# Kernel tuning notes

Hardware: AMD Instinct MI355X
Metric: run time of the kernel (lower is better)

## Reference

```python
"""One inference step of a hybrid decoder trunk (1 layer) for a prompt group and a sample group
sharing the same weights.

Layer (pre-RMSNorm, plain residual adds):
  xn = RMSNorm(h)
  z  = xn @ w_in  (single combined projection; columns partitioned among head groups)
      [ q (8x128) | k (8x128) | v (8x128) | g (1024) | u (1024) | vg (1024) ]
  retention head group (8 heads): rotary q/k, multi-scale decay gamma_h = 1 - 2^(-5-h),
      chunkwise-recurrent form (chunk 128), per-head RMS group norm, swish(g) gate -> 1024 ch
  chunk spatial-gating head group (8 groups x 128 ch): u*(W_s[g] vn + b[g]) inside 128-aligned chunks,
      W_s masked lower-triangular (diagonal included), vn = LayerNorm(gelu(vg)) -> 1024 ch
  h = h + concat(ret, gmlp) @ w_o
  ConvFFN: a = RMSNorm(h) @ w_up (2*D_FF), causal depthwise conv width 3 over positions,
      split -> silu(gate) * up -> @ w_down ; h = h + ffn
  per-layer embedding: h = h + (p[i] @ w_ple_proj) * sigmoid(RMSNorm(h) @ w_ple_gate)
Final RMSNorm.

Inputs:
  x_prompt (BATCH, SEQ, D_MODEL), x_sample (DEC_BATCH, DEC_SEQ, D_MODEL)
  p_prompt (DEPTH, BATCH, SEQ, 256), p_sample (DEPTH, DEC_BATCH, DEC_SEQ, 256)
  state_ret  (DEPTH, DEC_BATCH, RET_HEADS, RET_DK, RET_DV)  retention recurrent matrix state
  state_conv (DEPTH, DEC_BATCH, CONV_W-1, 2*D_FF)          last 2 up-projected rows of the ConvFFN
  weights with leading DEPTH axis, g_final (D_MODEL,)
Outputs (tuple):
  y_prompt          (BATCH, SEQ, D_MODEL)
  y_sample          (DEC_BATCH, DEC_SEQ, D_MODEL)
  ret_state_prompt  (DEPTH, BATCH, RET_HEADS, RET_DK, RET_DV)
  conv_state_prompt (DEPTH, BATCH, CONV_W-1, 2*D_FF)
  ret_state_sample  (DEPTH, DEC_BATCH, RET_HEADS, RET_DK, RET_DV)
  conv_state_sample (DEPTH, DEC_BATCH, CONV_W-1, 2*D_FF)
  gm_v_sample       (DEPTH, DEC_BATCH, DEC_SEQ, GM_WIDTH)  normalised v rows of the new chunk
"""
import math
import jax, jax.numpy as jnp
from jax import lax

D_MODEL = 2048
BATCH = 4
SEQ = 2048
DEPTH = 1
DEC_BATCH = 128
DEC_SEQ = 1
PAST_LEN = 16384

RET_HEADS = 8
RET_DK = 128
RET_DV = 128
RET_QK = RET_HEADS * RET_DK
RET_WIDTH = RET_HEADS * RET_DV
RET_CHUNK = 128
GM_GROUPS = 8
GM_GROUP_DIM = 128
GM_WIDTH = GM_GROUPS * GM_GROUP_DIM
GM_CHUNK = 128
MIX_WIDTH = RET_WIDTH + GM_WIDTH
IN_COLS = 2 * RET_QK + 2 * RET_WIDTH + 2 * GM_WIDTH
D_FF = 5632
CONV_W = 3
PLE_DIM = 256
ROPE_THETA = 10000.0
EPS = 1e-6


_SPLITS = [RET_QK, 2 * RET_QK, 2 * RET_QK + RET_WIDTH, 2 * RET_QK + 2 * RET_WIDTH,
           2 * RET_QK + 2 * RET_WIDTH + GM_WIDTH]


def _rmsnorm(x, g):
    x32 = x.astype(jnp.float32)
    y = x32 * lax.rsqrt(jnp.mean(x32 * x32, axis=-1, keepdims=True) + EPS)
    return (y * g.astype(jnp.float32)).astype(x.dtype)


def _layernorm(x, g, b):
    x32 = x.astype(jnp.float32)
    mu = jnp.mean(x32, axis=-1, keepdims=True)
    xc = x32 - mu
    y = xc * lax.rsqrt(jnp.mean(xc * xc, axis=-1, keepdims=True) + EPS)
    return (y * g.astype(jnp.float32) + b.astype(jnp.float32)).astype(x.dtype)


def _rope(x, pos):
    dh = x.shape[-1]
    half = dh // 2
    inv = ROPE_THETA ** (-jnp.arange(0, dh, 2, dtype=jnp.float32) / dh)
    ang = pos.astype(jnp.float32)[:, None] * inv[None, :]
    cos = jnp.cos(ang)[None, :, None, :]
    sin = jnp.sin(ang)[None, :, None, :]
    x1, x2 = x[..., :half], x[..., half:]
    return jnp.concatenate([x1 * cos - x2 * sin, x2 * cos + x1 * sin], axis=-1)


def _ret_chunk_len(L):
    if L % RET_CHUNK == 0:
        return RET_CHUNK
    if L < RET_CHUNK:
        return L
    return math.gcd(L, RET_CHUNK)


def _retention(q, k, v, S0):
    """Chunkwise-recurrent retention, exactly equal to S_t = gamma S_{t-1} + k_t v_t^T, o_t = q_t S_t.
    q, k: (B, L, H, DK) f32; v: (B, L, H, DV) f32; S0: (B, H, DK, DV) f32."""
    B, L, H, _ = q.shape
    c = _ret_chunk_len(L)
    n = L // c
    log_g = jnp.log1p(-jnp.exp2(-5.0 - jnp.arange(H, dtype=jnp.float32)))
    idx = jnp.arange(c, dtype=jnp.float32)
    diff = idx[:, None] - idx[None, :]
    dmask = jnp.where(diff >= 0, jnp.exp(log_g[:, None, None] * jnp.maximum(diff, 0.0)), 0.0)
    q_dec = jnp.exp(log_g[:, None] * (idx + 1.0))[..., None]
    k_dec = jnp.exp(log_g[:, None] * (c - 1.0 - idx))[..., None]
    c_dec = jnp.exp(log_g * c)[:, None, None]

    def to_chunks(t):
        return t.reshape(B, n, c, H, t.shape[-1]).transpose(1, 0, 3, 2, 4)

    def step(S, xs):
        qc, kc, vc = xs
        sc = jnp.einsum('bhid,bhjd->bhij', qc, kc) * dmask
        o = (jnp.einsum('bhij,bhje->bhie', sc, vc)
             + jnp.einsum('bhid,bhde->bhie', qc * q_dec, S))
        S = S * c_dec + jnp.einsum('bhjd,bhje->bhde', kc * k_dec, vc)
        return S, o

    S, o = lax.scan(step, S0, (to_chunks(q), to_chunks(k), to_chunks(v)))
    o = o.transpose(1, 0, 3, 2, 4).reshape(B, L, H, -1)
    return o, S


def _chunk_spatial(vn, ws, bs):
    """Per-group causal position mixing inside 128-aligned chunks.
    vn: (B, L, GM_WIDTH); ws: (G, C, C); bs: (G, C). Position within chunk = t mod C."""
    B, L, C = vn.shape
    c = L if L <= GM_CHUNK else GM_CHUNK
    Lp = -(-L // c) * c
    if Lp != L:
        vn = jnp.pad(vn, ((0, 0), (0, Lp - L), (0, 0)))
    n = Lp // c
    vr = vn.reshape(B, n, c, GM_GROUPS, GM_GROUP_DIM)
    mask = jnp.tril(jnp.ones((c, c), dtype=bool))
    wm = jnp.where(mask[None], ws[:, :c, :c], 0.0).astype(vn.dtype)
    out = jnp.einsum('gts,bnsgd->bntgd', wm, vr) + bs[:, :c].T.astype(vn.dtype)[None, None, :, :, None]
    return out.reshape(B, Lp, C)[:, :L]


def _layer(h, p, pos, S0, conv_buf, g_attn, w_in, gm_ln_g, gm_ln_b, gm_ws, gm_bs, w_o,
           g_ffn, w_up, conv_w, conv_b, w_down, g_ple, w_ple_gate, w_ple_proj):
    B, L, _ = h.shape
    dt = h.dtype
    xn = _rmsnorm(h, g_attn)
    z = xn @ w_in
    q, k, v, g, u, vg = jnp.split(z, _SPLITS, axis=-1)
    q = _rope(q.reshape(B, L, RET_HEADS, RET_DK).astype(jnp.float32), pos)
    k = _rope(k.reshape(B, L, RET_HEADS, RET_DK).astype(jnp.float32), pos) * (RET_DK ** -0.5)
    v = v.reshape(B, L, RET_HEADS, RET_DV).astype(jnp.float32)
    o, S_new = _retention(q, k, v, S0.astype(jnp.float32))
    o = o * lax.rsqrt(jnp.mean(o * o, axis=-1, keepdims=True) + EPS)
    ret_out = o.reshape(B, L, RET_WIDTH).astype(dt) * jax.nn.silu(g)
    u = jax.nn.gelu(u)
    vn = _layernorm(jax.nn.gelu(vg), gm_ln_g, gm_ln_b)
    gm_out = u * _chunk_spatial(vn, gm_ws, gm_bs)
    h = h + jnp.concatenate([ret_out, gm_out], axis=-1) @ w_o
    a = _rmsnorm(h, g_ffn) @ w_up
    a_ext = jnp.concatenate([conv_buf.astype(dt), a], axis=1)
    ac = (a_ext[:, 0:L] * conv_w[0] + a_ext[:, 1:L + 1] * conv_w[1]
          + a_ext[:, 2:L + 2] * conv_w[2] + conv_b)
    gate, up = jnp.split(ac, 2, axis=-1)
    h = h + (jax.nn.silu(gate) * up) @ w_down
    conv_new = a_ext[:, -(CONV_W - 1):]
    h = h + (p.astype(dt) @ w_ple_proj) * jax.nn.sigmoid(_rmsnorm(h, g_ple) @ w_ple_gate)
    return h, S_new, conv_new, vn


def setup_inputs(seed: int = 0) -> dict:
    key = jax.random.key(seed)
    ks = jax.random.split(key, 24)
    f32 = jnp.float32
    nrm = lambda k, shp, s: jax.random.normal(k, shp, f32) * s
    return {
        "x_prompt": nrm(ks[0], (BATCH, SEQ, D_MODEL), 1.0),
        "x_sample": nrm(ks[1], (DEC_BATCH, DEC_SEQ, D_MODEL), 1.0),
        "p_prompt": nrm(ks[2], (DEPTH, BATCH, SEQ, PLE_DIM), 1.0),
        "p_sample": nrm(ks[3], (DEPTH, DEC_BATCH, DEC_SEQ, PLE_DIM), 1.0),
        "state_ret": nrm(ks[4], (DEPTH, DEC_BATCH, RET_HEADS, RET_DK, RET_DV), 0.3),
        "state_conv": nrm(ks[5], (DEPTH, DEC_BATCH, CONV_W - 1, 2 * D_FF), 1.0),
        "g_attn": 1.0 + nrm(ks[6], (DEPTH, D_MODEL), 0.02),
        "w_in": nrm(ks[7], (DEPTH, D_MODEL, IN_COLS), D_MODEL ** -0.5),
        "gm_ln_g": 1.0 + nrm(ks[8], (DEPTH, GM_WIDTH), 0.02),
        "gm_ln_b": nrm(ks[9], (DEPTH, GM_WIDTH), 0.02),
        "gm_ws": nrm(ks[10], (DEPTH, GM_GROUPS, GM_CHUNK, GM_CHUNK), GM_CHUNK ** -0.5),
        "gm_bs": 1.0 + nrm(ks[11], (DEPTH, GM_GROUPS, GM_CHUNK), 0.02),
        "w_o": nrm(ks[12], (DEPTH, MIX_WIDTH, D_MODEL), MIX_WIDTH ** -0.5),
        "g_ffn": 1.0 + nrm(ks[13], (DEPTH, D_MODEL), 0.02),
        "w_up": nrm(ks[14], (DEPTH, D_MODEL, 2 * D_FF), D_MODEL ** -0.5),
        "conv_w": nrm(ks[15], (DEPTH, CONV_W, 2 * D_FF), CONV_W ** -0.5),
        "conv_b": nrm(ks[16], (DEPTH, 2 * D_FF), 0.02),
        "w_down": nrm(ks[17], (DEPTH, D_FF, D_MODEL), D_FF ** -0.5),
        "g_ple": 1.0 + nrm(ks[18], (DEPTH, D_MODEL), 0.02),
        "w_ple_gate": nrm(ks[19], (DEPTH, D_MODEL, D_MODEL), D_MODEL ** -0.5),
        "w_ple_proj": nrm(ks[20], (DEPTH, PLE_DIM, D_MODEL), PLE_DIM ** -0.5),
        "g_final": 1.0 + nrm(ks[21], (D_MODEL,), 0.02),
    }


def reference(x_prompt, x_sample, p_prompt, p_sample, state_ret, state_conv,
              g_attn, w_in, gm_ln_g, gm_ln_b, gm_ws, gm_bs, w_o, g_ffn, w_up, conv_w, conv_b,
              w_down, g_ple, w_ple_gate, w_ple_proj, g_final):
    Bp, Lp, _ = x_prompt.shape
    Bs, Ls, _ = x_sample.shape
    pos_p = jnp.arange(Lp, dtype=jnp.int32)
    pos_s = PAST_LEN + jnp.arange(Ls, dtype=jnp.int32)
    hp, hs = x_prompt, x_sample
    ret_p, conv_p, ret_s, conv_s, gmv_s = [], [], [], [], []
    for i in range(DEPTH):
        w = (g_attn[i], w_in[i], gm_ln_g[i], gm_ln_b[i], gm_ws[i], gm_bs[i], w_o[i],
             g_ffn[i], w_up[i], conv_w[i], conv_b[i], w_down[i], g_ple[i], w_ple_gate[i], w_ple_proj[i])
        S0p = jnp.zeros((Bp, RET_HEADS, RET_DK, RET_DV), jnp.float32)
        cb0p = jnp.zeros((Bp, CONV_W - 1, 2 * D_FF), x_prompt.dtype)
        hp, Sp, cp, _ = _layer(hp, p_prompt[i], pos_p, S0p, cb0p, *w)
        hs, Ss, cs, vs = _layer(hs, p_sample[i], pos_s, state_ret[i], state_conv[i], *w)
        ret_p.append(Sp.astype(state_ret.dtype))
        conv_p.append(cp.astype(state_conv.dtype))
        ret_s.append(Ss.astype(state_ret.dtype))
        conv_s.append(cs.astype(state_conv.dtype))
        gmv_s.append(vs)
    y_prompt = _rmsnorm(hp, g_final)
    y_sample = _rmsnorm(hs, g_final)
    return (y_prompt, y_sample, jnp.stack(ret_p), jnp.stack(conv_p),
            jnp.stack(ret_s), jnp.stack(conv_s), jnp.stack(gmv_s))
```

## Files before the change

### kernel.hip

```cpp
#include <hip/hip_runtime.h>
#include <hip/hip_cooperative_groups.h>
#include <cstdio>
#include <cstdint>
#include <cmath>
namespace cg = cooperative_groups;

#ifndef MK_N_LAUNCHES
#define MK_N_LAUNCHES 1
#endif

namespace pg8 {
#define PG8_LAS __attribute__((address_space(3)))
typedef unsigned short bf16_t;
typedef short bf16x8 __attribute__((ext_vector_type(8)));
typedef float f32x4 __attribute__((ext_vector_type(4)));
typedef unsigned u32x4 __attribute__((ext_vector_type(4)));
constexpr int BM = 256, BK = 64, HALF = 128, HTB = HALF * BK * 2  , STAGE_BYTES = 8 * HTB, NXCD = 8, WGM = 8;

__host__ __device__ __forceinline__ int lds_byte(int r, int c) { const int st = (r >> 4) * 2 + (c >> 5), rr = r & 15, cc = c & 31, ob = rr * 64 + cc * 2; return st * 1024 + (ob ^ (((ob >> 9) & 1) << 5)); }
__host__ __device__ __forceinline__ void stage_rc(int b, int& R, int& C) { const int st = b / 1024, sb = b % 1024, swz = sb ^ (((sb >> 9) & 1) << 5); R = (st >> 1) * 16 + swz / 64; C = (st & 1) * 32 + (swz % 64) / 2; }
__host__ __device__ __forceinline__ int perm32(int rho) { const int n = rho >> 4, i = rho & 15; return 8 * (i >> 2) + 4 * n + (i & 3); }

struct Unit { int pm, pn; };
struct Gemm { const bf16_t* A; const bf16_t* Bt; int M, N, K; };
// ... 215 lines not shown
constexpr int NPHASE = 10;
constexpr size_t MiB = 1u << 20;
constexpr size_t WS_BAR = 0, BAR_BYTES = 16384;
constexpr size_t WS_SS1 = 64 * 1024, WS_SS2 = 128 * 1024, WS_SS3 = 192 * 1024, WS_STATS = 256 * 1024;
constexpr size_t WS_ROPE = 1 * MiB, WS_ROPES = 2 * MiB;
constexpr size_t WS_WIN = 4 * MiB, WS_WO = 28 * MiB, WS_WUP = 36 * MiB, WS_WDN = 80 * MiB, WS_WG = 102 * MiB, WS_WP = 110 * MiB;
constexpr size_t WS_AB = 112 * MiB, WS_PB = 145 * MiB, WS_MIX = 150 * MiB, WS_Z = 183 * MiB, WS_ACT = 183 * MiB, WS_KV = 281 * MiB, WS_PP = 281 * MiB;
constexpr size_t WS_RAW = 313 * MiB, WS_AS = 335 * MiB, WS_END = 346 * MiB;
static_assert(WS_AB + (size_t)MT * D * 2 <= WS_PB && WS_PB + (size_t)MT * PLE * 2 <= WS_MIX && WS_MIX + (size_t)MT * D * 2 <= WS_Z, "ws map 1");
static_assert(WS_Z + (size_t)MT * NIN * 2 <= WS_KV && WS_ACT + (size_t)MT * DFF * 2 <= WS_KV && WS_KV + (size_t)512 * 16384 * 4 <= WS_RAW, "ws map 2");
static_assert(WS_RAW + (size_t)128 * 4 * NUP * 4 <= WS_AS && WS_AS + (size_t)MS * NUP * 4 <= WS_END && WS_PP + (size_t)MT * D * 4 <= WS_END, "ws map 3");
constexpr size_t O_RETP = 17039360, O_CONVP = 17563648, O_RETS = 17653760, O_CONVS = 34430976, O_GMV = 37314560, O_END = 37445632;
constexpr int LDS_BYTES = 147456, MISC_OFF = LDS_BYTES - 256;
constexpr int LDP = 136;
constexpr int TILE_B = 128 * LDP * 2;

struct Params { const float* in[22]; float* out; unsigned char* ws; float log2g[8]; float invf[64]; int ph_lo, ph_hi, use_cg, pad; };

#define LDS_WAIT() asm volatile("s_waitcnt lgkmcnt(0)" ::: "memory")
__device__ __forceinline__ float lo16(unsigned u) { return __uint_as_float(u << 16); }
__device__ __forceinline__ float hi16(unsigned u) { return __uint_as_float(u & 0xffff0000u); }
__device__ __forceinline__ float bf2f(bf16 b) { return __uint_as_float((unsigned)b << 16); }
__device__ __forceinline__ unsigned pk2(float lo, float hi) { return pg8::cvt_pk_bf16(lo, hi); }
__device__ __forceinline__ bf16 f2bf(float f) { return (bf16)(pg8::cvt_pk_bf16(f, 0.f) & 0xffffu); }
__device__ __forceinline__ float sigmoid_(float x) { return __builtin_amdgcn_rcpf(1.0f + __builtin_amdgcn_exp2f(-1.44269504089f * x)); }
__device__ __forceinline__ float silu_(float x) { return x * sigmoid_(x); }
__device__ __forceinline__ float gelu_(float x) { return x * sigmoid_(1.5957691216f * (x + 0.044715f * x * x * x)); }
__device__ __forceinline__ float wave_sum(float v) {
#pragma unroll
    for (int o = 1; o < 64; o <<= 1) v += __shfl_xor(v, o);
    return v;
}
__device__ __forceinline__ void atomic_addf(float* p, float v) { (void)__hip_atomic_fetch_add(p, v, __ATOMIC_RELAXED, __HIP_MEMORY_SCOPE_AGENT); }
template <int CTRL> __device__ __forceinline__ float dppf(float x) { return __int_as_float(__builtin_amdgcn_update_dpp(0, __float_as_int(x), CTRL, 0xf, 0xf, false)); }

using pg8::Unit;
struct EpiZ {
    static constexpr bool PERM = true, AFTER_DRAIN = false;
    bf16* Z;
    __device__ __forceinline__ void operator()(const f32x4 (&acc)[2][2][4][2], const Unit& u, int wr, int wc, int fr, int fq) const {
        const int row0 = u.pm * 256 + wr * 64 + fr, col0 = u.pn * 256 + wc * 32 + 8 * fq;
        const int mode = u.pn < 12 ? 0 : (u.pn < 16 ? 1 : 2);
#pragma unroll
        for (int ai = 0; ai < 2; ++ai)
#pragma unroll
            for (int m = 0; m < 4; ++m) { bf16* rowp = Z + (size_t)(row0 + ai * 128 + m * 16) * NIN + col0;
#pragma unroll
                for (int bj = 0; bj < 2; ++bj) { f32x4 v0 = acc[ai][bj][m][0], v1 = acc[ai][bj][m][1];
                    if (mode == 1) {
#pragma unroll
                        for (int j = 0; j < 4; ++j) { v0[j] = silu_(v0[j]); v1[j] = silu_(v1[j]); } }
                    else if (mode == 2) {
#pragma unroll
                        for (int j = 0; j < 4; ++j) { v0[j] = gelu_(v0[j]); v1[j] = gelu_(v1[j]); } }
                    v4u w; w.x = pk2(v0[0], v0[1]); w.y = pk2(v0[2], v0[3]); w.z = pk2(v1[0], v1[1]); w.w = pk2(v1[2], v1[3]);
                    *(v4u*)(rowp + bj * 128) = w; } }
    }
};
template <bool BASE_BF16> struct EpiRes {
    static constexpr bool PERM = true, AFTER_DRAIN = false;
    const float* base; bf16* hb; float* ss;
    __device__ __forceinline__ void operator()(const f32x4 (&acc)[2][2][4][2], const Unit& u, int wr, int wc, int fr, int fq) const {
        const int row0 = u.pm * 256 + wr * 64 + fr, col0 = u.pn * 256 + wc * 32 + 8 * fq;
        float sacc[2][4];
#pragma unroll
        for (int ai = 0; ai < 2; ++ai) {
            f32x4 bs[4][2][2];
// ... 37 lines not shown
    __device__ __forceinline__ void operator()(const f32x4 (&acc)[2][2][4][2], const Unit& u, int wr, int wc, int fr, int fq) const {
        const int row0 = u.pm * 256 + wr * 64 + fr, col0 = u.pn * 256 + wc * 32 + 8 * fq;
        float sacc[2][4];
#pragma unroll
        for (int ai = 0; ai < 2; ++ai) {
            v4u hw[4][2], pw[4][2]; float r2[4];
#pragma unroll
            for (int m = 0; m < 4; ++m) { const int row = row0 + ai * 128 + m * 16; r2[m] = ss2[row];
#pragma unroll
                for (int bj = 0; bj < 2; ++bj) { hw[m][bj] = *(const v4u*)(hb + (size_t)row * D + col0 + bj * 128); pw[m][bj] = *(const v4u*)(pp + (size_t)row * D + col0 + bj * 128); } }
#pragma unroll
            for (int m = 0; m < 4; ++m) { const size_t off = (size_t)(row0 + ai * 128 + m * 16) * D + col0; float s = 0.f;
                const float rr = __builtin_amdgcn_rsqf(r2[m] * (1.0f / D) + EPS);
#pragma unroll
                for (int bj = 0; bj < 2; ++bj) { const v4u h4 = hw[m][bj], p4 = pw[m][bj];
                    const f32x4 hv0 = {lo16(h4.x), hi16(h4.x), lo16(h4.y), hi16(h4.y)}, hv1 = {lo16(h4.z), hi16(h4.z), lo16(h4.w), hi16(h4.w)};
                    const f32x4 pv0 = {lo16(p4.x), hi16(p4.x), lo16(p4.y), hi16(p4.y)}, pv1 = {lo16(p4.z), hi16(p4.z), lo16(p4.w), hi16(p4.w)};
                    const f32x4 a0 = acc[ai][bj][m][0], a1 = acc[ai][bj][m][1]; f32x4 o0, o1;
#pragma unroll
                    for (int j = 0; j < 4; ++j) { o0[j] = hv0[j] + pv0[j] * sigmoid_(rr * a0[j]); o1[j] = hv1[j] + pv1[j] * sigmoid_(rr * a1[j]); }
                    *(f32x4*)(h + off + bj * 128) = o0; *(f32x4*)(h + off + bj * 128 + 4) = o1;
                    s += ((o0[0] * o0[0] + o0[1] * o0[1]) + (o0[2] * o0[2] + o0[3] * o0[3])) + ((o1[0] * o1[0] + o1[1] * o1[1]) + (o1[2] * o1[2] + o1[3] * o1[3])); }
                s += __shfl_xor(s, 16); s += __shfl_xor(s, 32); sacc[ai][m] = s; }
            asm volatile("" ::: "memory"); }
        if (fq == 0) {
#pragma unroll
            for (int ai = 0; ai < 2; ++ai)
#pragma unroll
                for (int m = 0; m < 4; ++m) atomic_addf(ss3 + row0 + ai * 128 + m * 16, sacc[ai][m]); }
    }
};
struct EpiUp {
    static constexpr bool PERM = false, AFTER_DRAIN = false;
    bf16* act; float* raw; const float* ss1; const float* cw; const float* cb;
    __device__ __forceinline__ void operator()(const f32x4 (&acc)[2][2][4][2], const Unit& u, int wr, int wc, int fr, int fq) const {
        const int row0 = u.pm * 256 + wr * 64 + fr;
        float rs[2][4];
#pragma unroll
        for (int ai = 0; ai < 2; ++ai)
#pragma unroll
            for (int m = 0; m < 4; ++m) rs[ai][m] = __builtin_amdgcn_rsqf(ss1[row0 + ai * 128 + m * 16] * (1.0f / D) + EPS);
#pragma unroll
        for (int n = 0; n < 2; ++n) {
            const int cg_ = u.pn * 128 + wc * 32 + 16 * n + 4 * fq;
            const f32x4 w0g = *(const f32x4*)(cw + cg_), w1g = *(const f32x4*)(cw + NUP + cg_), w2g = *(const f32x4*)(cw + 2 * NUP + cg_), bg = *(const f32x4*)(cb + cg_);
            const f32x4 w0u = *(const f32x4*)(cw + DFF + cg_), w1u = *(const f32x4*)(cw + NUP + DFF + cg_), w2u = *(const f32x4*)(cw + 2 * NUP + DFF + cg_), bu = *(const f32x4*)(cb + DFF + cg_);
#pragma unroll
            for (int ai = 0; ai < 2; ++ai) {
                f32x4 pg = {0.f, 0.f, 0.f, 0.f}, pu = {0.f, 0.f, 0.f, 0.f};
#pragma unroll
                for (int m = 0; m < 4; ++m) {
                    const int row = row0 + ai * 128 + m * 16;
                    const f32x4 g = acc[ai][0][m][n] * rs[ai][m], up = acc[ai][1][m][n] * rs[ai][m];
                    if (m == 0 && fr < 2) { float* rp = raw + ((size_t)(row >> 6) * 4 + 2 + fr) * NUP + cg_; *(f32x4*)rp = g; *(f32x4*)(rp + DFF) = up; }
                    if (m == 3 && fr >= 14) { float* rp = raw + ((size_t)(row >> 6) * 4 + (fr - 14)) * NUP + cg_; *(f32x4*)rp = g; *(f32x4*)(rp + DFF) = up; }
                    f32x4 o;
#pragma unroll
                    for (int j = 0; j < 4; ++j) {
                        const float g1 = dppf<0x121>(fr == 15 ? pg[j] : g[j]), g2 = dppf<0x122>(fr >= 14 ? pg[j] : g[j]);
                        const float u1 = dppf<0x121>(fr == 15 ? pu[j] : up[j]), u2 = dppf<0x122>(fr >= 14 ? pu[j] : up[j]);
                        const float ag = w0g[j] * g2 + w1g[j] * g1 + w2g[j] * g[j] + bg[j];
                        const float au = w0u[j] * u2 + w1u[j] * u1 + w2u[j] * up[j] + bu[j];
                        o[j] = silu_(ag) * au; }
                    v2u w; w.x = pk2(o[0], o[1]); w.y = pk2(o[2], o[3]);
                    *(v2u*)(act + (size_t)row * DFF + cg_) = w;
                    pg = g; pu = up; } } }
    }
};

template <int RT, class F>
__device__ __forceinline__ void skinny_gemm(LAS unsigned char* lds, const bf16* A, const bf16* Bt, int N, int K, int u0, int ustride, const F& f) {
    const int tid = threadIdx.x, lane = tid & 63, w = tid >> 6, fr = lane & 15, fq = lane >> 4;
    constexpr int nrb = 8 / RT, ROWS = 16 * RT;
    const int nunits = nrb * (N / 32), kw = K / 8;
    LAS float* red = (LAS float*)lds;
    for (int u = u0; u < nunits; u += ustride) {
        const int rb = u % nrb, cb = u / nrb, row0 = rb * ROWS, col0 = cb * 32;
        f32x4 acc[RT][2];
#pragma unroll
        for (int rt = 0; rt < RT; ++rt) { acc[rt][0] = (f32x4){0.f, 0.f, 0.f, 0.f}; acc[rt][1] = (f32x4){0.f, 0.f, 0.f, 0.f}; }
        const bf16* ap = A + (size_t)(row0 + fr) * K + w * kw + 8 * fq;
        const bf16* bp = Bt + (size_t)(col0 + fr) * K + w * kw + 8 * fq;
        if constexpr (RT <= 2) {
            int k = 0;
            for (; k + 256 <= kw; k += 256) { bf16x8 bq[8][2], aq[8][RT];
#pragma unroll
                for (int kk = 0; kk < 8; ++kk) { bq[kk][0] = *(const bf16x8*)(bp + k + 32 * kk); bq[kk][1] = *(const bf16x8*)(bp + (size_t)16 * K + k + 32 * kk);
#pragma unroll
                    for (int rt = 0; rt < RT; ++rt) aq[kk][rt] = *(const bf16x8*)(ap + (size_t)rt * 16 * K + k + 32 * kk); }
#pragma unroll
                for (int kk = 0; kk < 8; ++kk)
#pragma unroll
                    for (int rt = 0; rt < RT; ++rt) { acc[rt][0] = __builtin_amdgcn_mfma_f32_16x16x32_bf16(bq[kk][0], aq[kk][rt], acc[rt][0], 0, 0, 0); acc[rt][1] = __builtin_amdgcn_mfma_f32_16x16x32_bf16(bq[kk][1], aq[kk][rt], acc[rt][1], 0, 0, 0); } }
            for (; k < kw; k += 32) { const bf16x8 b0 = *(const bf16x8*)(bp + k), b1 = *(const bf16x8*)(bp + (size_t)16 * K + k);
#pragma unroll
                for (int rt = 0; rt < RT; ++rt) { const bf16x8 av = *(const bf16x8*)(ap + (size_t)rt * 16 * K + k);
                    acc[rt][0] = __builtin_amdgcn_mfma_f32_16x16x32_bf16(b0, av, acc[rt][0], 0, 0, 0); acc[rt][1] = __builtin_amdgcn_mfma_f32_16x16x32_bf16(b1, av, acc[rt][1], 0, 0, 0); } }
        } else {
#pragma unroll 2
        for (int k = 0; k < kw; k += 32) {
// ... 114 lines not shown
        float o1[8], o2[8];
#pragma unroll
        for (int p = 0; p < 4; ++p) { const f32x4 cs = c.cs[it][p]; const float a0 = lo16(r.x1[it][p]), a1 = hi16(r.x1[it][p]), b0 = lo16(r.x2[it][p]), b1 = hi16(r.x2[it][p]);
            o1[2 * p] = (a0 * cs[0] - b0 * cs[1]) * sc; o2[2 * p] = (b0 * cs[0] + a0 * cs[1]) * sc;
            o1[2 * p + 1] = (a1 * cs[2] - b1 * cs[3]) * sc; o2[2 * p + 1] = (b1 * cs[2] + a1 * cs[3]) * sc; }
        if (!TRANS) { v4u w1, w2;
#pragma unroll
            for (int p = 0; p < 4; ++p) { w1[p] = pk2(o1[2 * p], o1[2 * p + 1]); w2[p] = pk2(o2[2 * p], o2[2 * p + 1]); }
            *(LAS v4u*)(dst + j * LDP + 8 * d8) = w1; *(LAS v4u*)(dst + j * LDP + 64 + 8 * d8) = w2; }
        else {
#pragma unroll
            for (int i = 0; i < 8; ++i) { dst[(8 * d8 + i) * LDP + j] = f2bf(o1[i]); dst[(64 + 8 * d8 + i) * LDP + j] = f2bf(o2[i]); } }
    }
}
__device__ __forceinline__ void tile_load(TileX& t, const bf16* zb, int tid) {
#pragma unroll
    for (int it = 0; it < 4; ++it) { const int idx = tid + 512 * it, j = idx >> 4, c8 = idx & 15; t.x[it] = *(const v4u*)(zb + (size_t)j * NIN + 8 * c8); }
}
__device__ __forceinline__ void tile_commit_T(LAS bf16* dst, const TileX& t, int tid) {
#pragma unroll
    for (int it = 0; it < 4; ++it) { const int idx = tid + 512 * it, j = idx >> 4, c8 = idx & 15;
#pragma unroll
        for (int p = 0; p < 4; ++p) { dst[(8 * c8 + 2 * p) * LDP + j] = (bf16)(t.x[it][p] & 0xffffu); dst[(8 * c8 + 2 * p + 1) * LDP + j] = (bf16)(t.x[it][p] >> 16); } }
}

__global__ void __launch_bounds__(512, 2) mk_fwd(Params a) {
    extern __shared__ __attribute__((aligned(16))) unsigned char lds_raw[];
    LAS unsigned char* lds = (LAS unsigned char*)lds_raw;
    const int tid = threadIdx.x, lane = tid & 63, wave = __builtin_amdgcn_readfirstlane(tid >> 6), fr = lane & 15, fq = lane >> 4;
    const int G = gridDim.x, blk = blockIdx.x;
    const int gw = blk * 8 + wave, NGW = G * 8;
    const int gt = blk * 512 + tid, NGT = G * 512;
    unsigned char* ws = a.ws;
    const float* x_p = a.in[0]; const float* x_s = a.in[1]; const float* p_p = a.in[2]; const float* p_s = a.in[3];
    const float* state_ret = a.in[4]; const float* state_conv = a.in[5];
    const float* gm_ln_g = a.in[8]; const float* gm_ln_b = a.in[9]; const float* gm_ws = a.in[10]; const float* gm_bs = a.in[11];
    const float* conv_w = a.in[15]; const float* conv_b = a.in[16]; const float* g_final = a.in[21];
    float* out = a.out;
    float* SS1 = (float*)(ws + WS_SS1); float* SS2 = (float*)(ws + WS_SS2); float* SS3 = (float*)(ws + WS_SS3); float* STATS = (float*)(ws + WS_STATS);
    float* ROPE = (float*)(ws + WS_ROPE); float* ROPES = (float*)(ws + WS_ROPES);
    bf16* Win_t = (bf16*)(ws + WS_WIN); bf16* Wo_t = (bf16*)(ws + WS_WO); bf16* Wup_t = (bf16*)(ws + WS_WUP); bf16* Wdn_t = (bf16*)(ws + WS_WDN); bf16* Wg_t = (bf16*)(ws + WS_WG); bf16* Wp_t = (bf16*)(ws + WS_WP);
    bf16* AB = (bf16*)(ws + WS_AB); bf16* PB = (bf16*)(ws + WS_PB); bf16* MIX = (bf16*)(ws + WS_MIX); bf16* Z = (bf16*)(ws + WS_Z); bf16* ACT = (bf16*)(ws + WS_ACT);
    float* KV = (float*)(ws + WS_KV); bf16* PP = (bf16*)(ws + WS_PP); float* RAW = (float*)(ws + WS_RAW); float* AS = (float*)(ws + WS_AS);

    volatile LAS unsigned* MISC = (volatile LAS unsigned*)(lds + MISC_OFF);
    if (tid < 64) MISC[tid] = 0u;
    __syncthreads();
    XcdBarrier bar; bar.bar = (unsigned*)(ws + WS_BAR); bar.x = 0; bar.st = nullptr;
    if (MK_N_LAUNCHES == 1) bar = xcd_barrier_post((unsigned*)(ws + WS_BAR), MISC + 8);
    const int lo = a.ph_lo, hi = a.ph_hi;
#ifndef PHMASK
#define PHMASK 0xffff
#endif
#define IN(k) (((PHMASK >> (k)) & 1) && lo <= (k) && (k) < hi)
#define SEAM(k) do { if (IN(k) && IN((k) + 1)) { if (a.use_cg) cg::this_grid().sync(); else xcd_barrier(bar); } } while (0)

    if (IN(0)) {
        LAS float* scr = (LAS float*)(lds + wave * 16640);
        constexpr int I_IN = (D / 64) * (NIN / 64), I_O = (D / 64) * (D / 64), I_UP = (D / 64) * (NUP / 64), I_DN = (DFF / 64) * (D / 64), I_G = I_O, I_P = (PLE / 64) * (D / 64);
        constexpr int NITEMS = I_IN + I_O + I_UP + I_DN + I_G + I_P;
        for (int it = gw; it < NITEMS; it += NGW) {
            int r = it;
            if (r < I_UP) { transpose_item(a.in[14], D, NUP, a.in[13], Wup_t, true, scr, r, lane); continue; } r -= I_UP;
            if (r < I_IN) { transpose_item(a.in[7], D, NIN, a.in[6], Win_t, false, scr, r, lane); continue; } r -= I_IN;
            if (r < I_DN) { transpose_item(a.in[17], DFF, D, nullptr, Wdn_t, false, scr, r, lane); continue; } r -= I_DN;
            if (r < I_O) { transpose_item(a.in[12], D, D, nullptr, Wo_t, false, scr, r, lane); continue; } r -= I_O;
            if (r < I_G) { transpose_item(a.in[19], D, D, a.in[18], Wg_t, false, scr, r, lane); continue; } r -= I_G;
            transpose_item(a.in[20], PLE, D, nullptr, Wp_t, false, scr, r, lane);
        }
        for (int m = gw; m < MT; m += NGW) rms_row_to_bf16(m < MP ? x_p + (size_t)m * D : x_s + (size_t)(m - MP) * D, AB + (size_t)m * D, lane);
        for (int i = gt; i < MT * PLE / 4; i += NGT) { const f32x4 v = i < MP * PLE / 4 ? ((const f32x4*)p_p)[i] : ((const f32x4*)p_s)[i - MP * PLE / 4]; v2u w; w.x = pk2(v[0], v[1]); w.y = pk2(v[2], v[3]); ((v2u*)PB)[i] = w; }
        for (int i = gt; i < SEQ * 64 + 64; i += NGT) { const int pos = i < SEQ * 64 ? (i >> 6) : 16384, fi = i & 63;
            const float ang = (float)pos * a.invf[fi]; double t = (double)ang * 0.15915494309189535; t -= __builtin_rint(t); const float rev = (float)t;
            float* dst = i < SEQ * 64 ? ROPE + 2 * (size_t)i : ROPES + 2 * fi; dst[0] = __builtin_amdgcn_cosf(rev); dst[1] = __builtin_amdgcn_sinf(rev); }
        for (int i = gt; i < MT; i += NGT) { SS1[i] = 0.f; SS2[i] = 0.f; SS3[i] = 0.f; }
    }
// ... 166 lines not shown
                float wv[8] = {wl[it][0][0], wl[it][0][1], wl[it][0][2], wl[it][0][3], wl[it][1][0], wl[it][1][1], wl[it][1][2], wl[it][1][3]};
#pragma unroll
                for (int j = 0; j < 8; ++j) if (8 * d8 + j > t) wv[j] = 0.f;
                v4u w; w.x = pk2(wv[0], wv[1]); w.y = pk2(wv[2], wv[3]); w.z = pk2(wv[4], wv[5]); w.w = pk2(wv[6], wv[7]); *(LAS v4u*)(T0 + t * LDP + 8 * d8) = w;
                const float mean = st[it][0], rstd = st[it][1];
#pragma unroll
                for (int p = 0; p < 4; ++p) { T1[(8 * d8 + 2 * p) * LDP + t] = f2bf((lo16(xv[it][p]) - mean) * rstd * lg[2 * p] + lb[2 * p]); T1[(8 * d8 + 2 * p + 1) * LDP + t] = f2bf((hi16(xv[it][p]) - mean) * rstd * lg[2 * p + 1] + lb[2 * p + 1]); } }
            __syncthreads();
            { const bf16* up = Z + (R0 + t_) * NIN + 4096 + 128 * grp + 4 * fq;
#pragma unroll
              for (int ct = 0; ct < 8; ++ct) uu[ct] = *(const v2u*)(up + 16 * ct); }
            f32x4 acc[8];
#pragma unroll
            for (int ct = 0; ct < 8; ++ct) acc[ct] = (f32x4){0.f, 0.f, 0.f, 0.f};
            mm128(acc, T0, T1, wave, fr, fq);
            bf16* mp = MIX + (R0 + t_) * D + 1024 + 128 * grp + 4 * fq;
#pragma unroll
            for (int ct = 0; ct < 8; ++ct) { v2u w;
                w.x = pk2((acc[ct][0] + bsv) * lo16(uu[ct].x), (acc[ct][1] + bsv) * hi16(uu[ct].x)); w.y = pk2((acc[ct][2] + bsv) * lo16(uu[ct].y), (acc[ct][3] + bsv) * hi16(uu[ct].y)); *(v2u*)(mp + 16 * ct) = w; }
            __syncthreads(); }
    }
    SEAM(3);

    if (IN(4)) {
        { pg8::Gemm g{MIX, Wo_t, MP, D, D}; pg8::StaticOrder S; S.init(MP, D, G, blk); EpiRes<false> E{x_p, AB, SS1};
          pg8::gemm_phase<EpiRes<false>, pg8::StaticOrder, true, true>(lds, g, S, E); }
        auto f = [&](int s, int n, float v) { const float o = x_s[(size_t)s * D + n] + v; AB[(size_t)(MP + s) * D + n] = f2bf(o);
            const float q = half_wave_sum(o * o); if ((lane & 31) == 0) atomic_addf(SS1 + MP + s, q); };
        skinny_gemm<2>(lds, MIX + (size_t)MP * D, Wo_t, D, D, blk, G, f);
    }
    SEAM(4);

    if (IN(5)) {
        { pg8::Gemm g{AB, Wup_t, MP, NUP, D}; pg8::StaticOrder S; S.init(MP, NUP, G, blk); EpiUp E{ACT, RAW, SS1, conv_w, conv_b};
          pg8::gemm_phase<EpiUp, pg8::StaticOrder, true, true>(lds, g, S, E); }
        auto f = [&](int s, int n, float v) { const int within = n & 255, col = (within >> 7) * DFF + 128 * (n >> 8) + (within & 127);
            AS[(size_t)s * NUP + col] = v * __builtin_amdgcn_rsqf(SS1[MP + s] * (1.0f / D) + EPS); };
        if (blk >= 128) skinny_gemm<8>(lds, AB + (size_t)MP * D, Wup_t, NUP, D, blk - 128, 128, f);
    }
    SEAM(5);

    if (IN(6)) {
        for (int i = gt; i < 128 * 2 * (DFF / 4); i += NGT) { const int c4 = i % (DFF / 4), gr = i / (DFF / 4), rr = gr & 1, Gp = gr >> 1, c = 4 * c4; const bool first = (Gp & 31) == 0;
            const float* rg = RAW + (size_t)Gp * 4 * NUP; const float* rp = rg - 4 * NUP; const f32x4 z4 = {0.f, 0.f, 0.f, 0.f};
            f32x4 a0g, a0u, a1g, a1u, a2g, a2u;
            a0g = *(const f32x4*)(rg + (2 + rr) * NUP + c); a0u = *(const f32x4*)(rg + (2 + rr) * NUP + DFF + c);
            if (rr) { a1g = *(const f32x4*)(rg + 2 * NUP + c); a1u = *(const f32x4*)(rg + 2 * NUP + DFF + c); a2g = first ? z4 : *(const f32x4*)(rp + NUP + c); a2u = first ? z4 : *(const f32x4*)(rp + NUP + DFF + c); }
            else { a1g = first ? z4 : *(const f32x4*)(rp + NUP + c); a1u = first ? z4 : *(const f32x4*)(rp + NUP + DFF + c); a2g = first ? z4 : *(const f32x4*)(rp + c); a2u = first ? z4 : *(const f32x4*)(rp + DFF + c); }
            const f32x4 ag = *(const f32x4*)(conv_w + c) * a2g + *(const f32x4*)(conv_w + NUP + c) * a1g + *(const f32x4*)(conv_w + 2 * NUP + c) * a0g + *(const f32x4*)(conv_b + c);
            const f32x4 au = *(const f32x4*)(conv_w + DFF + c) * a2u + *(const f32x4*)(conv_w + NUP + DFF + c) * a1u + *(const f32x4*)(conv_w + 2 * NUP + DFF + c) * a0u + *(const f32x4*)(conv_b + DFF + c);
            v2u w; w.x = pk2(silu_(ag[0]) * au[0], silu_(ag[1]) * au[1]); w.y = pk2(silu_(ag[2]) * au[2], silu_(ag[3]) * au[3]);
            *(v2u*)(ACT + (size_t)(64 * Gp + rr) * DFF + c) = w; }
        for (int i = gt; i < MS * (DFF / 4); i += NGT) { const int c4 = i % (DFF / 4), s = i / (DFF / 4), c = 4 * c4;
            const float* sc0 = state_conv + (size_t)s * 2 * NUP; const float* sc1 = sc0 + NUP; const float* as = AS + (size_t)s * NUP;
            const f32x4 a0g = *(const f32x4*)(as + c), a0u = *(const f32x4*)(as + DFF + c), a1g = *(const f32x4*)(sc1 + c), a1u = *(const f32x4*)(sc1 + DFF + c), a2g = *(const f32x4*)(sc0 + c), a2u = *(const f32x4*)(sc0 + DFF + c);
            const f32x4 ag = *(const f32x4*)(conv_w + c) * a2g + *(const f32x4*)(conv_w + NUP + c) * a1g + *(const f32x4*)(conv_w + 2 * NUP + c) * a0g + *(const f32x4*)(conv_b + c);
            const f32x4 au = *(const f32x4*)(conv_w + DFF + c) * a2u + *(const f32x4*)(conv_w + NUP + DFF + c) * a1u + *(const f32x4*)(conv_w + 2 * NUP + DFF + c) * a0u + *(const f32x4*)(conv_b + DFF + c);
            v2u w; w.x = pk2(silu_(ag[0]) * au[0], silu_(ag[1]) * au[1]); w.y = pk2(silu_(ag[2]) * au[2], silu_(ag[3]) * au[3]);
            *(v2u*)(ACT + (size_t)(MP + s) * DFF + c) = w;
            float* cs = out + O_CONVS + (size_t)s * 2 * NUP; *(f32x4*)(cs + c) = a1g; *(f32x4*)(cs + DFF + c) = a1u; *(f32x4*)(cs + NUP + c) = a0g; *(f32x4*)(cs + NUP + DFF + c) = a0u; }
        for (int i = gt; i < 4 * 2 * (NUP / 4); i += NGT) { const int c4 = i % (NUP / 4), bk = i / (NUP / 4), b = bk >> 1, k = bk & 1;
            *(f32x4*)(out + O_CONVP + (size_t)bk * NUP + 4 * c4) = *(const f32x4*)(RAW + ((size_t)(32 * b + 31) * 4 + k) * NUP + 4 * c4); }
    }
    SEAM(6);

    if (IN(7)) {
        { pg8::Gemm g{ACT, Wdn_t, MP, D, DFF}; pg8::StaticOrder S; S.init(MP, D, G, blk); EpiRes<true> E{nullptr, AB, SS2};
          pg8::gemm_phase<EpiRes<true>, pg8::StaticOrder, true, true>(lds, g, S, E); }
        auto f = [&](int s, int n, float v) { const size_t o_ = (size_t)(MP + s) * D + n; const float o = bf2f(AB[o_]) + v; AB[o_] = f2bf(o);
            const float q = half_wave_sum(o * o); if ((lane & 31) == 0) atomic_addf(SS2 + MP + s, q); };
        skinny_gemm<2>(lds, ACT + (size_t)MP * DFF, Wdn_t, D, DFF, blk, G, f);
// ... 1 lines not shown
    SEAM(7);

    if (IN(8)) {
#ifndef T_A
        { int Kp = PLE; asm volatile("" : "+s"(Kp));
          pg8::Gemm g{PB, Wp_t, MP, D, Kp}; pg8::StaticOrder S; S.init(MP, D, G, blk); EpiPP E{PP};
          pg8::gemm_phase<EpiPP, pg8::StaticOrder, true, true>(lds, g, S, E); }
#endif
#ifndef T_B
        { pg8::Gemm g{AB, Wg_t, MP, D, D}; pg8::StaticOrder S; S.init(MP, D, G, blk); EpiGate E{PP, AB, out, SS2, SS3};
          pg8::gemm_phase<EpiGate, pg8::StaticOrder, true, true>(lds, g, S, E); }
#endif
#ifndef T_C
        auto f1 = [&](int s, int n, float v) { PP[(size_t)(MP + s) * D + n] = f2bf(v); };
        skinny_gemm<2>(lds, PB + (size_t)MP * PLE, Wp_t, D, PLE, blk, G, f1);
#endif
#ifndef T_D
        auto f2 = [&](int s, int n, float v) { const size_t o_ = (size_t)(MP + s) * D + n; const float r2 = __builtin_amdgcn_rsqf(SS2[MP + s] * (1.0f / D) + EPS);
            const float o = bf2f(AB[o_]) + bf2f(PP[o_]) * sigmoid_(r2 * v); out[o_] = o; const float q = half_wave_sum(o * o); if ((lane & 31) == 0) atomic_addf(SS3 + MP + s, q); };
        skinny_gemm<2>(lds, AB + (size_t)MP * D, Wg_t, D, D, blk, G, f2);
#endif
    }
    SEAM(8);

    if (IN(9)) {
        for (int m = gw; m < MT; m += NGW) { f32x4* hr = (f32x4*)(out + (size_t)m * D) + lane; const f32x4* gr = (const f32x4*)g_final + lane;
            const float r = __builtin_amdgcn_rsqf(SS3[m] * (1.0f / D) + EPS);
#pragma unroll
            for (int j = 0; j < 8; ++j) hr[64 * j] = hr[64 * j] * gr[64 * j] * r; }
    }
#undef IN
#undef SEAM
}

extern "C" void kernel_launch(void* const* d_in, const int* in_sizes, int n_in, void* d_out, int out_size, void* d_ws, size_t ws_size, hipStream_t stream) {
    static int grid = 0;
    if (grid == 0) {
        if (n_in != 22 || out_size != (int)O_END || ws_size < WS_END) { fprintf(stderr, "kernel_launch: unexpected shapes: n_in %d out %d ws %zu\n", n_in, out_size, ws_size); grid = -1; return; }
        int dev = 0, cus = 0, per_cu = 0;
        if (hipGetDevice(&dev) != hipSuccess || hipDeviceGetAttribute(&cus, hipDeviceAttributeMultiprocessorCount, dev) != hipSuccess) { grid = -1; return; }
        if (hipFuncSetAttribute((const void*)mk_fwd, hipFuncAttributeMaxDynamicSharedMemorySize, LDS_BYTES) != hipSuccess) { fprintf(stderr, "kernel_launch: hipFuncSetAttribute failed\n"); grid = -1; return; }
        if (hipOccupancyMaxActiveBlocksPerMultiprocessor(&per_cu, (const void*)mk_fwd, 512, LDS_BYTES) != hipSuccess || per_cu < 1) fprintf(stderr, "kernel_launch: occupancy query says %d\n", per_cu);
        (void)hipGetLastError();
        grid = cus;
        if (grid != 256) fprintf(stderr, "kernel_launch: %d CUs (built for 256)\n", grid);
    }
    if (grid < 0) return;
    if (hipMemsetAsync((char*)d_ws + WS_BAR, 0, BAR_BYTES, stream) != hipSuccess) { fprintf(stderr, "kernel_launch: memset failed\n"); return; }
    Params p{};
    for (int i = 0; i < 22; ++i) p.in[i] = (const float*)d_in[i];
    p.out = (float*)d_out; p.ws = (unsigned char*)d_ws;
    for (int h = 0; h < 8; ++h) p.log2g[h] = (float)std::log2(1.0 - std::exp2(-5.0 - (double)h));
    for (int i = 0; i < 64; ++i) p.invf[i] = powf(10000.0f, -(float)i / 64.0f);
    p.use_cg = 0; p.pad = 0;
#if MK_N_LAUNCHES == 1
    void* args[] = {&p};
#ifdef PROBE_K
    p.ph_lo = 0; p.ph_hi = PROBE_K + 1;
    (void)hipLaunchCooperativeKernel((const void*)mk_fwd, dim3(grid), dim3(512), args, LDS_BYTES, stream);
    if (hipMemsetAsync((char*)d_ws + WS_BAR, 0, BAR_BYTES, stream) != hipSuccess) return;
#endif
    p.ph_lo = 0; p.ph_hi = NPHASE;
    hipError_t e = hipLaunchCooperativeKernel((const void*)mk_fwd, dim3(grid), dim3(512), args, LDS_BYTES, stream);
    if (e != hipSuccess) fprintf(stderr, "kernel_launch: cooperative launch failed: %s\n", hipGetErrorString(e));
#else
    for (int ph = 0; ph < NPHASE; ++ph) { p.ph_lo = ph; p.ph_hi = ph + 1; hipLaunchKernelGGL(mk_fwd, dim3(grid), dim3(512), LDS_BYTES, stream, p); }
// ... 3 lines not shown
```

Measured before the change: 1.184 ms.

## Stage conv weights in LDS, split gate/up epilogue, run sample up-proj on MFMA tiles

The up-projection epilogue now stages the conv weights and biases for each wave's columns in LDS instead of loading them from global memory per fragment. It also processes the gate and up halves one after the other, with simpler DPP neighbour shifts, to reduce register pressure. The 128-row sample up-projection moves from a skinny GEMM to the tiled MFMA gemm_phase with a new single-unit order and epilogue, run on half the blocks. Workspace pointers become macros, probably to save registers. The risks are extra LDS use at a fixed offset and wasted compute from padding the sample rows to a 256-row tile.

```diff
diff --git a/kernel.hip b/kernel.hip
--- a/kernel.hip
+++ b/kernel.hip
@@ -271,7 +271,7 @@
     return v;
 }
 __device__ __forceinline__ void atomic_addf(float* p, float v) { (void)__hip_atomic_fetch_add(p, v, __ATOMIC_RELAXED, __HIP_MEMORY_SCOPE_AGENT); }
-template <int CTRL> __device__ __forceinline__ float dppf(float x) { return __int_as_float(__builtin_amdgcn_update_dpp(0, __float_as_int(x), CTRL, 0xf, 0xf, false)); }
+template <int CTRL> __device__ __forceinline__ float dppf(float x) { return __int_as_float(__builtin_amdgcn_mov_dpp(__float_as_int(x), CTRL, 0xf, 0xf, false)); }
 
 using pg8::Unit;
 struct EpiZ {
@@ -375,9 +375,13 @@
 };
 struct EpiUp {
     static constexpr bool PERM = false, AFTER_DRAIN = false;
-    bf16* act; float* raw; const float* ss1; const float* cw; const float* cb;
+    bf16* act; float* raw; const float* ss1; const float* cw; const float* cb; LAS float* wl;
     __device__ __forceinline__ void operator()(const f32x4 (&acc)[2][2][4][2], const Unit& u, int wr, int wc, int fr, int fq) const {
         const int row0 = u.pm * 256 + wr * 64 + fr;
+        LAS float* wb = wl + (wr * 4 + wc) * 256;
+        { const int l = fq * 16 + fr, v = l >> 3, c4 = l & 7;
+          const float* src = ((v & 3) == 3 ? cb : cw + (v & 3) * NUP) + (v >> 2) * DFF + u.pn * 128 + wc * 32 + 4 * c4;
+          *(LAS f32x4*)(wb + v * 32 + 4 * c4) = *(const f32x4*)src; }
         float rs[2][4];
 #pragma unroll
         for (int ai = 0; ai < 2; ++ai)
@@ -386,29 +390,61 @@
 #pragma unroll
         for (int n = 0; n < 2; ++n) {
             const int cg_ = u.pn * 128 + wc * 32 + 16 * n + 4 * fq;
-            const f32x4 w0g = *(const f32x4*)(cw + cg_), w1g = *(const f32x4*)(cw + NUP + cg_), w2g = *(const f32x4*)(cw + 2 * NUP + cg_), bg = *(const f32x4*)(cb + cg_);
-            const f32x4 w0u = *(const f32x4*)(cw + DFF + cg_), w1u = *(const f32x4*)(cw + NUP + DFF + cg_), w2u = *(const f32x4*)(cw + 2 * NUP + DFF + cg_), bu = *(const f32x4*)(cb + DFF + cg_);
+            const volatile LAS f32x4* wv = (const volatile LAS f32x4*)(wb + 16 * n + 4 * fq);
 #pragma unroll
             for (int ai = 0; ai < 2; ++ai) {
-                f32x4 pg = {0.f, 0.f, 0.f, 0.f}, pu = {0.f, 0.f, 0.f, 0.f};
+                f32x4 l1g = {0.f, 0.f, 0.f, 0.f}, l2g = l1g, l1u = l1g, l2u = l1g;
 #pragma unroll
                 for (int m = 0; m < 4; ++m) {
                     const int row = row0 + ai * 128 + m * 16;
-                    const f32x4 g = acc[ai][0][m][n] * rs[ai][m], up = acc[ai][1][m][n] * rs[ai][m];
-                    if (m == 0 && fr < 2) { float* rp = raw + ((size_t)(row >> 6) * 4 + 2 + fr) * NUP + cg_; *(f32x4*)rp = g; *(f32x4*)(rp + DFF) = up; }
-                    if (m == 3 && fr >= 14) { float* rp = raw + ((size_t)(row >> 6) * 4 + (fr - 14)) * NUP + cg_; *(f32x4*)rp = g; *(f32x4*)(rp + DFF) = up; }
+                    f32x4 sg;
+                    { const f32x4 g = acc[ai][0][m][n] * rs[ai][m];
+                      if (m == 0 && fr < 2) *(f32x4*)(raw + ((size_t)(row >> 6) * 4 + 2 + fr) * NUP + cg_) = g;
+                      if (m == 3 && fr >= 14) *(f32x4*)(raw + ((size_t)(row >> 6) * 4 + (fr - 14)) * NUP + cg_) = g;
+                      f32x4 r1, r2, x1, x2;
+#pragma unroll
+                      for (int j = 0; j < 4; ++j) { r1[j] = dppf<0x121>(g[j]); r2[j] = dppf<0x122>(g[j]); }
+#pragma unroll
+                      for (int j = 0; j < 4; ++j) { x1[j] = fr == 0 ? l1g[j] : r1[j]; x2[j] = fr < 2 ? l2g[j] : r2[j]; }
+                      l1g = r1; l2g = r2;
+                      const f32x4 w0 = wv[0], w1 = wv[8], w2 = wv[16], bb = wv[24];
+                      const f32x4 ag = w0 * x2 + w1 * x1 + w2 * g + bb;
+#pragma unroll
+                      for (int j = 0; j < 4; ++j) sg[j] = silu_(ag[j]);
+                      asm volatile("" : "+v"(sg)); }
                     f32x4 o;
-#pragma unroll
-                    for (int j = 0; j < 4; ++j) {
-                        const float g1 = dppf<0x121>(fr == 15 ? pg[j] : g[j]), g2 = dppf<0x122>(fr >= 14 ? pg[j] : g[j]);
-                        const float u1 = dppf<0x121>(fr == 15 ? pu[j] : up[j]), u2 = dppf<0x122>(fr >= 14 ? pu[j] : up[j]);
-                        const float ag = w0g[j] * g2 + w1g[j] * g1 + w2g[j] * g[j] + bg[j];
-                        const float au = w0u[j] * u2 + w1u[j] * u1 + w2u[j] * up[j] + bu[j];
-                        o[j] = silu_(ag) * au; }
+                    { const f32x4 up = acc[ai][1][m][n] * rs[ai][m];
+                      if (m == 0 && fr < 2) *(f32x4*)(raw + ((size_t)(row >> 6) * 4 + 2 + fr) * NUP + DFF + cg_) = up;
+                      if (m == 3 && fr >= 14) *(f32x4*)(raw + ((size_t)(row >> 6) * 4 + (fr - 14)) * NUP + DFF + cg_) = up;
+                      f32x4 r1, r2, x1, x2;
+#pragma unroll
+                      for (int j = 0; j < 4; ++j) { r1[j] = dppf<0x121>(up[j]); r2[j] = dppf<0x122>(up[j]); }
+#pragma unroll
+                      for (int j = 0; j < 4; ++j) { x1[j] = fr == 0 ? l1u[j] : r1[j]; x2[j] = fr < 2 ? l2u[j] : r2[j]; }
+                      l1u = r1; l2u = r2;
+                      const f32x4 w0 = wv[32], w1 = wv[40], w2 = wv[48], bb = wv[56];
+                      o = (w0 * x2 + w1 * x1 + w2 * up + bb) * sg; }
                     v2u w; w.x = pk2(o[0], o[1]); w.y = pk2(o[2], o[3]);
-                    *(v2u*)(act + (size_t)row * DFF + cg_) = w;
-                    pg = g; pu = up; } } }
-    }
+                    *(v2u*)(act + (size_t)row * DFF + cg_) = w; } } }
+    }
+};
+
+struct EpiAS {
+    static constexpr bool PERM = false, AFTER_DRAIN = false;
+    float* as; const float* ss1;
+    __device__ __forceinline__ void operator()(const f32x4 (&acc)[2][2][4][2], const Unit& u, int wr, int wc, int fr, int fq) const {
+#pragma unroll
+        for (int m = 0; m < 4; ++m) { const int s_ = wr * 64 + m * 16 + fr; const float r = __builtin_amdgcn_rsqf(ss1[MP + s_] * (1.0f / D) + EPS);
+#pragma unroll
+            for (int n = 0; n < 2; ++n) { const int cg_ = u.pn * 128 + wc * 32 + 16 * n + 4 * fq;
+                *(f32x4*)(as + (size_t)s_ * NUP + cg_) = acc[0][0][m][n] * r; *(f32x4*)(as + (size_t)s_ * NUP + DFF + cg_) = acc[0][1][m][n] * r; } }
+    }
+};
+struct SampleOrder {
+    int idx;
+    __device__ __forceinline__ bool next(int i, Unit& u) const { if (i != 0 || idx < 0) return false; u.pm = MP / 256; u.pn = idx; return true; }
+    __device__ __forceinline__ void a_ready(const Unit&) const {}
+    __device__ __forceinline__ void done(const Unit&) const {}
 };
 
 template <int RT, class F>
@@ -589,16 +625,41 @@
     const int gw = blk * 8 + wave, NGW = G * 8;
     const int gt = blk * 512 + tid, NGT = G * 512;
     unsigned char* ws = a.ws;
-    const float* x_p = a.in[0]; const float* x_s = a.in[1]; const float* p_p = a.in[2]; const float* p_s = a.in[3];
-    const float* state_ret = a.in[4]; const float* state_conv = a.in[5];
-    const float* gm_ln_g = a.in[8]; const float* gm_ln_b = a.in[9]; const float* gm_ws = a.in[10]; const float* gm_bs = a.in[11];
-    const float* conv_w = a.in[15]; const float* conv_b = a.in[16]; const float* g_final = a.in[21];
-    float* out = a.out;
-    float* SS1 = (float*)(ws + WS_SS1); float* SS2 = (float*)(ws + WS_SS2); float* SS3 = (float*)(ws + WS_SS3); float* STATS = (float*)(ws + WS_STATS);
-    float* ROPE = (float*)(ws + WS_ROPE); float* ROPES = (float*)(ws + WS_ROPES);
-    bf16* Win_t = (bf16*)(ws + WS_WIN); bf16* Wo_t = (bf16*)(ws + WS_WO); bf16* Wup_t = (bf16*)(ws + WS_WUP); bf16* Wdn_t = (bf16*)(ws + WS_WDN); bf16* Wg_t = (bf16*)(ws + WS_WG); bf16* Wp_t = (bf16*)(ws + WS_WP);
-    bf16* AB = (bf16*)(ws + WS_AB); bf16* PB = (bf16*)(ws + WS_PB); bf16* MIX = (bf16*)(ws + WS_MIX); bf16* Z = (bf16*)(ws + WS_Z); bf16* ACT = (bf16*)(ws + WS_ACT);
-    float* KV = (float*)(ws + WS_KV); bf16* PP = (bf16*)(ws + WS_PP); float* RAW = (float*)(ws + WS_RAW); float* AS = (float*)(ws + WS_AS);
+#define x_p (a.in[0])
+#define x_s (a.in[1])
+#define p_p (a.in[2])
+#define p_s (a.in[3])
+#define state_ret (a.in[4])
+#define state_conv (a.in[5])
+#define gm_ln_g (a.in[8])
+#define gm_ln_b (a.in[9])
+#define gm_ws (a.in[10])
+#define gm_bs (a.in[11])
+#define conv_w (a.in[15])
+#define conv_b (a.in[16])
+#define g_final (a.in[21])
+#define out (a.out)
+#define SS1 ((float*)(ws + WS_SS1))
+#define SS2 ((float*)(ws + WS_SS2))
+#define SS3 ((float*)(ws + WS_SS3))
+#define STATS ((float*)(ws + WS_STATS))
+#define ROPE ((float*)(ws + WS_ROPE))
+#define ROPES ((float*)(ws + WS_ROPES))
+#define Win_t ((bf16*)(ws + WS_WIN))
+#define Wo_t ((bf16*)(ws + WS_WO))
+#define Wup_t ((bf16*)(ws + WS_WUP))
+#define Wdn_t ((bf16*)(ws + WS_WDN))
+#define Wg_t ((bf16*)(ws + WS_WG))
+#define Wp_t ((bf16*)(ws + WS_WP))
+#define AB ((bf16*)(ws + WS_AB))
+#define PB ((bf16*)(ws + WS_PB))
+#define MIX ((bf16*)(ws + WS_MIX))
+#define Z ((bf16*)(ws + WS_Z))
+#define ACT ((bf16*)(ws + WS_ACT))
+#define KV ((float*)(ws + WS_KV))
+#define PP ((bf16*)(ws + WS_PP))
+#define RAW ((float*)(ws + WS_RAW))
+#define AS ((float*)(ws + WS_AS))
 
     volatile LAS unsigned* MISC = (volatile LAS unsigned*)(lds + MISC_OFF);
     if (tid < 64) MISC[tid] = 0u;
@@ -831,11 +892,10 @@
     SEAM(4);
 
     if (IN(5)) {
-        { pg8::Gemm g{AB, Wup_t, MP, NUP, D}; pg8::StaticOrder S; S.init(MP, NUP, G, blk); EpiUp E{ACT, RAW, SS1, conv_w, conv_b};
+        { pg8::Gemm g{AB, Wup_t, MP, NUP, D}; pg8::StaticOrder S; S.init(MP, NUP, G, blk); EpiUp E{ACT, RAW, SS1, conv_w, conv_b, (LAS float*)(lds + 131072)};
           pg8::gemm_phase<EpiUp, pg8::StaticOrder, true, true>(lds, g, S, E); }
-        auto f = [&](int s, int n, float v) { const int within = n & 255, col = (within >> 7) * DFF + 128 * (n >> 8) + (within & 127);
-            AS[(size_t)s * NUP + col] = v * __builtin_amdgcn_rsqf(SS1[MP + s] * (1.0f / D) + EPS); };
-        if (blk >= 128) skinny_gemm<8>(lds, AB + (size_t)MP * D, Wup_t, NUP, D, blk - 128, 128, f);
+        { pg8::Gemm g{AB, Wup_t, MP + 256, NUP, D}; SampleOrder S{(blk >= 128 && blk - 128 < NUP / 256) ? blk - 128 : -1}; EpiAS E{AS, SS1};
+          pg8::gemm_phase<EpiAS, SampleOrder, true, true>(lds, g, S, E); }
     }
     SEAM(5);
 
@@ -903,6 +963,41 @@
 #undef IN
 #undef SEAM
 }
+#undef x_p
+#undef x_s
+#undef p_p
+#undef p_s
+#undef state_ret
+#undef state_conv
+#undef gm_ln_g
+#undef gm_ln_b
+#undef gm_ws
+#undef gm_bs
+#undef conv_w
+#undef conv_b
+#undef g_final
+#undef out
+#undef SS1
+#undef SS2
+#undef SS3
+#undef STATS
+#undef ROPE
+#undef ROPES
+#undef Win_t
+#undef Wo_t
+#undef Wup_t
+#undef Wdn_t
+#undef Wg_t
+#undef Wp_t
+#undef AB
+#undef PB
+#undef MIX
+#undef Z
+#undef ACT
+#undef KV
+#undef PP
+#undef RAW
+#undef AS
 
 extern "C" void kernel_launch(void* const* d_in, const int* in_sizes, int n_in, void* d_out, int out_size, void* d_ws, size_t ws_size, hipStream_t stream) {
     static int grid = 0;
```

Measured after the change: 1.157 ms. 2.3% less time.
